# Performance work log

Measured on AMD Instinct MI355X. Metric: run time of the kernel, lower is better.

## Reference

```python
import math
import jax
import jax.numpy as jnp
from jax import lax
import numpy as np

D_MODEL = 1024
BATCH = 4
SEQ = 4096
DEPTH = 1
DEC_BATCH = 32
DEC_SEQ = 8
PAST_LEN = 16384
PAGE_SIZE = 128

D_FF = 2816
D_SSM = 2 * D_MODEL
SSD_HEAD_DIM = 64
SSD_HEADS = D_SSM // SSD_HEAD_DIM
SSD_GROUPS = 4
D_STATE = 128
D_CONV = 4
CONV_DIM = D_SSM + 2 * SSD_GROUPS * D_STATE
SSD_CHUNK = 128
ATT_HEAD_DIM = 64
ATT_HEADS = D_MODEL // ATT_HEAD_DIM
KV_HEADS = 4
Q_PER_KV = ATT_HEADS // KV_HEADS
ATT_DIM = ATT_HEADS * ATT_HEAD_DIM
KV_DIM = KV_HEADS * ATT_HEAD_DIM
Q_BLOCK = 128
IN_DIM = D_SSM + CONV_DIM + SSD_HEADS + ATT_DIM + 2 * KV_DIM + ATT_HEADS + 2 * D_MODEL
RMS_EPS = 1e-6


def rmsnorm(x, w):
    xf = x.astype(jnp.float32)
    y = xf * lax.rsqrt(jnp.mean(xf * xf, axis=-1, keepdims=True) + RMS_EPS)
    return (y * w.astype(jnp.float32)).astype(x.dtype)


def swiglu(x, w_gate, w_up, w_down):
    return (jax.nn.silu(x @ w_gate) * (x @ w_up)) @ w_down


def split_combined(proj):
    sizes = [D_SSM, CONV_DIM, SSD_HEADS, ATT_DIM, KV_DIM, KV_DIM, ATT_HEADS, D_MODEL, D_MODEL]
    offsets = [int(o) for o in np.cumsum(sizes)[:-1]]
    return jnp.split(proj, offsets, axis=-1)


def causal_conv(xbc, conv_prev, conv_w, conv_b):
    L = xbc.shape[1]
    xa = jnp.concatenate([conv_prev.astype(xbc.dtype), xbc], axis=1)
    y = conv_b + sum(xa[:, j:j + L] * conv_w[j] for j in range(D_CONV))
    return jax.nn.silu(y), xa[:, L:]


def ssd_scan(xh, dt, A, Bm, Cm, h0):
    f32 = jnp.float32
    b, L, nh, hp = xh.shape
    r = nh // SSD_GROUPS
    Q = min(SSD_CHUNK, L)
    pad = (-L) % Q
    x = xh.astype(f32)
    Bf = Bm.astype(f32)
    Cf = Cm.astype(f32)
    if pad:
        pw = ((0, 0), (0, pad), (0, 0), (0, 0))
        x = jnp.pad(x, pw)
        Bf = jnp.pad(Bf, pw)
        Cf = jnp.pad(Cf, pw)
        dt = jnp.pad(dt, ((0, 0), (0, pad), (0, 0)))
    nc = (L + pad) // Q
    x = x.reshape(b, nc, Q, SSD_GROUPS, r, hp)
    dtc = dt.reshape(b, nc, Q, SSD_GROUPS, r)
    Bc = Bf.reshape(b, nc, Q, SSD_GROUPS, D_STATE)
    Cc = Cf.reshape(b, nc, Q, SSD_GROUPS, D_STATE)
    a = dtc * A.reshape(SSD_GROUPS, r)
    acs = jnp.cumsum(a, axis=2)
    xdt = x * dtc[..., None]
    causal = jnp.tril(jnp.ones((Q, Q), dtype=bool))
    seg = acs[:, :, :, None] - acs[:, :, None, :]
    decay = jnp.exp(jnp.where(causal[None, None, :, :, None, None], seg, -jnp.inf))
    cb = jnp.einsum('bclgn,bcsgn->bclsg', Cc, Bc)
    y_diag = jnp.einsum('bclsgr,bcsgrp->bclgrp', cb[..., None] * decay, xdt)
    states = jnp.einsum('bclgn,bclgr,bclgrp->bcgrpn', Bc, jnp.exp(acs[:, :, -1:] - acs), xdt)
    chunk_decay = jnp.exp(acs[:, :, -1])

    def step(h, inp):
        dec, st = inp
        return dec[..., None, None] * h + st, h

    h_init = h0.astype(f32).reshape(b, SSD_GROUPS, r, hp, D_STATE)
    h_fin, h_prev = lax.scan(step, h_init, (jnp.moveaxis(chunk_decay, 1, 0), jnp.moveaxis(states, 1, 0)))
    h_prev = jnp.moveaxis(h_prev, 0, 1)
    y_off = jnp.einsum('bclgn,bcgrpn,bclgr->bclgrp', Cc, h_prev, jnp.exp(acs))
    y = (y_diag + y_off).reshape(b, nc * Q, nh, hp)[:, :L]
    return y, h_fin.reshape(b, nh, hp, D_STATE).astype(h0.dtype)


def ssd_branch(z, xbc, dt_raw, conv_prev, h0, p):
    b, L, _ = z.shape
    xc, conv_new = causal_conv(xbc, conv_prev, p['conv_w'], p['conv_b'])
    xs, Bm, Cm = jnp.split(xc, [D_SSM, D_SSM + SSD_GROUPS * D_STATE], axis=-1)
    xh = xs.reshape(b, L, SSD_HEADS, SSD_HEAD_DIM)
    Bm = Bm.reshape(b, L, SSD_GROUPS, D_STATE)
    Cm = Cm.reshape(b, L, SSD_GROUPS, D_STATE)
    dt = jax.nn.softplus(dt_raw.astype(jnp.float32) + p['dt_bias'].astype(jnp.float32))
    A = -jnp.exp(p['a_log'].astype(jnp.float32))
    y, h_new = ssd_scan(xh, dt, A, Bm, Cm, h0)
    y = y + p['d_skip'].astype(jnp.float32)[:, None] * xh.astype(jnp.float32)
    yg = y.reshape(b, L, D_SSM) * jax.nn.silu(z.astype(jnp.float32))
    yg = yg.reshape(b, L, SSD_GROUPS, D_SSM // SSD_GROUPS)
    yg = yg * lax.rsqrt(jnp.mean(yg * yg, axis=-1, keepdims=True) + RMS_EPS)
    yg = yg.reshape(b, L, D_SSM) * p['ssd_norm'].astype(jnp.float32)
    return yg.astype(z.dtype), h_new, conv_new


def fox_block(q, k, v, c_q, c_k, q_pos):
    s = jnp.einsum('bqkgd,bskd->bkgqs', q, k).astype(jnp.float32) * (ATT_HEAD_DIM ** -0.5)
    bias = jnp.transpose(c_q, (0, 2, 3, 1))[..., :, None] - jnp.transpose(c_k, (0, 2, 3, 1))[..., None, :]
    mask = jnp.arange(k.shape[1])[None, :] <= q_pos[:, None]
    s = jnp.where(mask, s + bias, -jnp.inf)
    prob = jax.nn.softmax(s, axis=-1)
    return jnp.einsum('bkgqs,bskd->bqkgd', prob.astype(v.dtype), v)


def fox_attention(q, k_all, v_all, logf_all):
    b, T = q.shape[:2]
    S = k_all.shape[1]
    past = S - T
    c = jnp.cumsum(logf_all.astype(jnp.float32), axis=1).reshape(b, S, KV_HEADS, Q_PER_KV)
    c_q = c[:, past:]
    qg = q.reshape(b, T, KV_HEADS, Q_PER_KV, ATT_HEAD_DIM)
    pos = past + jnp.arange(T)
    if T > Q_BLOCK and T % Q_BLOCK == 0:
        nb = T // Q_BLOCK
        qb = jnp.moveaxis(qg.reshape(b, nb, Q_BLOCK, KV_HEADS, Q_PER_KV, ATT_HEAD_DIM), 1, 0)
        cb = jnp.moveaxis(c_q.reshape(b, nb, Q_BLOCK, KV_HEADS, Q_PER_KV), 1, 0)
        o = lax.map(lambda blk: fox_block(blk[0], k_all, v_all, blk[1], c, blk[2]),
                    (qb, cb, pos.reshape(nb, Q_BLOCK)))
        o = jnp.moveaxis(o, 0, 1)
    else:
        o = fox_block(qg, k_all, v_all, c_q, c, pos)
    return o.reshape(b, T, ATT_DIM)


def trunk_layer(x, conv_prev, h0, past, p):
    b, L, _ = x.shape
    h = x + 0.5 * swiglu(rmsnorm(x, p['ffn1_norm']), p['ffn1_w_gate'], p['ffn1_w_up'], p['ffn1_w_down'])
    xn = rmsnorm(h, p['mix_norm'])
    z, xbc, dt_raw, q, k, v, f_raw, g_ssd, g_att = split_combined(xn @ p['w_in'])
    y_ssd, h_new, conv_new = ssd_branch(z, xbc, dt_raw, conv_prev, h0, p)
    q = rmsnorm(q.reshape(b, L, ATT_HEADS, ATT_HEAD_DIM), p['q_norm'])
    k = rmsnorm(k.reshape(b, L, KV_HEADS, ATT_HEAD_DIM), p['k_norm'])
    v = v.reshape(b, L, KV_HEADS, ATT_HEAD_DIM)
    logf = jax.nn.log_sigmoid(f_raw.astype(jnp.float32) + p['b_f'].astype(jnp.float32))
    if past is None:
        k_all, v_all, logf_all = k, v, logf
    else:
        k_past, v_past, logf_past = past
        k_all = jnp.concatenate([k_past.astype(k.dtype), k], axis=1)
        v_all = jnp.concatenate([v_past.astype(v.dtype), v], axis=1)
        logf_all = jnp.concatenate([logf_past.astype(jnp.float32), logf], axis=1)
    y_att = fox_attention(q, k_all, v_all, logf_all)
    merged = (jax.nn.sigmoid(g_ssd) * (y_ssd @ p['w_ssd_proj'])
              + jax.nn.sigmoid(g_att) * (y_att @ p['w_attn_proj']))
    h = h + merged @ p['w_out']
    h = h + 0.5 * swiglu(rmsnorm(h, p['ffn2_norm']), p['ffn2_w_gate'], p['ffn2_w_up'], p['ffn2_w_down'])
    return h, (k, v, logf, h_new, conv_new)


def setup_inputs(seed: int = 0) -> dict:
    key = jax.random.key(seed)
    ks = jax.random.split(key, 40)
    f32 = jnp.float32

    def nrm(k, shape, scale):
        return scale * jax.random.normal(k, shape, f32)

    n_pages = PAST_LEN // PAGE_SIZE
    n_used = DEC_BATCH * n_pages
    n_pool = n_used + max(1, n_used // 4)
    u = jax.random.uniform(ks[10], (DEPTH, SSD_HEADS), f32)
    dt0 = jnp.exp(u * (math.log(0.1) - math.log(0.001)) + math.log(0.001))
    return {
        'x_prompt': nrm(ks[0], (BATCH, SEQ, D_MODEL), 1.0),
        'x_sample': nrm(ks[1], (DEC_BATCH, DEC_SEQ, D_MODEL), 1.0),
        'cache_k': nrm(ks[2], (DEPTH, n_pool, PAGE_SIZE, KV_HEADS, ATT_HEAD_DIM), 1.0),
        'cache_v': nrm(ks[3], (DEPTH, n_pool, PAGE_SIZE, KV_HEADS, ATT_HEAD_DIM), 1.0),
        'cache_logf': jax.nn.log_sigmoid(3.0 + nrm(ks[4], (DEPTH, n_pool, PAGE_SIZE, ATT_HEADS), 1.0)),
        'state_ssm': nrm(ks[5], (DEPTH, DEC_BATCH, SSD_HEADS, SSD_HEAD_DIM, D_STATE), 0.1),
        'state_conv': nrm(ks[6], (DEPTH, DEC_BATCH, D_CONV - 1, CONV_DIM), 1.0),
        'page_table': jax.random.permutation(ks[7], n_pool)[:n_used].reshape(DEC_BATCH, n_pages).astype(jnp.int32),
        'ffn1_norm': 1.0 + nrm(ks[8], (DEPTH, D_MODEL), 0.02),
        'ffn1_w_gate': nrm(ks[9], (DEPTH, D_MODEL, D_FF), D_MODEL ** -0.5),
        'ffn1_w_up': nrm(ks[11], (DEPTH, D_MODEL, D_FF), D_MODEL ** -0.5),
        'ffn1_w_down': nrm(ks[12], (DEPTH, D_FF, D_MODEL), D_FF ** -0.5),
        'mix_norm': 1.0 + nrm(ks[13], (DEPTH, D_MODEL), 0.02),
        'w_in': nrm(ks[14], (DEPTH, D_MODEL, IN_DIM), D_MODEL ** -0.5),
        'conv_w': nrm(ks[15], (DEPTH, D_CONV, CONV_DIM), D_CONV ** -0.5),
        'conv_b': nrm(ks[16], (DEPTH, CONV_DIM), 0.01),
        'dt_bias': dt0 + jnp.log(-jnp.expm1(-dt0)),
        'a_log': jnp.log(jax.random.uniform(ks[17], (DEPTH, SSD_HEADS), f32, minval=1.0, maxval=16.0)),
        'd_skip': 1.0 + nrm(ks[18], (DEPTH, SSD_HEADS), 0.1),
        'ssd_norm': 1.0 + nrm(ks[19], (DEPTH, D_SSM), 0.02),
        'q_norm': 1.0 + nrm(ks[20], (DEPTH, ATT_HEAD_DIM), 0.02),
        'k_norm': 1.0 + nrm(ks[21], (DEPTH, ATT_HEAD_DIM), 0.02),
        'b_f': 3.0 + nrm(ks[22], (DEPTH, ATT_HEADS), 0.5),
        'w_ssd_proj': nrm(ks[23], (DEPTH, D_SSM, D_MODEL), D_SSM ** -0.5),
        'w_attn_proj': nrm(ks[24], (DEPTH, ATT_DIM, D_MODEL), ATT_DIM ** -0.5),
        'w_out': nrm(ks[25], (DEPTH, D_MODEL, D_MODEL), D_MODEL ** -0.5),
        'ffn2_norm': 1.0 + nrm(ks[26], (DEPTH, D_MODEL), 0.02),
        'ffn2_w_gate': nrm(ks[27], (DEPTH, D_MODEL, D_FF), D_MODEL ** -0.5),
        'ffn2_w_up': nrm(ks[28], (DEPTH, D_MODEL, D_FF), D_MODEL ** -0.5),
        'ffn2_w_down': nrm(ks[29], (DEPTH, D_FF, D_MODEL), D_FF ** -0.5),
    }


def reference(x_prompt, x_sample, cache_k, cache_v, cache_logf, state_ssm, state_conv, page_table,
              ffn1_norm, ffn1_w_gate, ffn1_w_up, ffn1_w_down, mix_norm, w_in, conv_w, conv_b,
# ... rest of the reference not shown
```

## Files before the change

kernel.hip:

```cpp
#include <hip/hip_runtime.h>
#include <cstdio>
#include <cstdint>
constexpr int NWAVES = 8;
constexpr int DMODEL = 1024, NBATCH = 4, SEQ = 4096, MP = NBATCH * SEQ, DECB = 32, DECS = 8, MS = DECB * DECS, MT = MP + MS;
constexpr int DFF = 2816, DSSM = 2048, SH = 32, SP = 64, SG = 4, SN = 128, CONVD = 3072, CHUNK = 128, NCHUNK = SEQ / CHUNK;
constexpr int AH = 16, KVH = 4, HD = 64, KVD = 256, INDIM = 8752, NWIN = 35 * 256;
constexpr int PAST = 16384, PAGE = 128, NPAGES = 128;
constexpr size_t O_YP = 0, O_YS = O_YP + (size_t)MP * 1024, O_KP = O_YS + (size_t)MS * 1024, O_VP = O_KP + (size_t)MP * 256, O_LFP = O_VP + (size_t)MP * 256,
    O_SSMP = O_LFP + (size_t)MP * 16, O_CONVP = O_SSMP + (size_t)NBATCH * SH * SP * SN, O_KS = O_CONVP + (size_t)NBATCH * 3 * CONVD, O_VS = O_KS + (size_t)MS * 256,
    O_LFS = O_VS + (size_t)MS * 256, O_SSMS = O_LFS + (size_t)MS * 16, O_CONVS = O_SSMS + (size_t)DECB * SH * SP * SN, O_END = O_CONVS + (size_t)DECB * 3 * CONVD;
static_assert(O_END == 35594240, "d_out map");
constexpr size_t al256(size_t x) { return (x + 255) & ~(size_t)255; }
constexpr size_t WS_CTL = 0, CTL_ZERO_BYTES = 1u << 20;
constexpr int CW_BAR = 4096, CW_Q4 = 8192, CW_QMAX2 = 8256, CW_KMAX2 = 8320;
constexpr size_t CTL_SSQH = 256 * 1024, CTL_SSQH2 = 512 * 1024;
constexpr size_t WS_PAR = al256(WS_CTL + CTL_ZERO_BYTES);
constexpr int PAR_QN = 0, PAR_KN = 64, PAR_DTB = 128, PAR_BF = 160, PAR_ALOG = 192, PAR_DSKIP = 224, PAR_END = 256;
constexpr size_t WS_SSQX = al256(WS_PAR + 4096);
constexpr size_t WS_WGU1 = al256(WS_SSQX + (size_t)MT * 8);
constexpr size_t WS_WD1 = al256(WS_WGU1 + (size_t)5632 * 1024 * 2);
constexpr size_t WS_WIN = al256(WS_WD1 + (size_t)1024 * 2816 * 2);
constexpr size_t WS_WSP = al256(WS_WIN + (size_t)NWIN * 1024 * 2);
constexpr size_t WS_WAP = al256(WS_WSP + (size_t)1024 * 2048 * 2);
constexpr size_t WS_WO = al256(WS_WAP + (size_t)1024 * 1024 * 2);
// ... 65 lines not shown
        const int nig = WGM * nN, gid = wgid / nig, fm = gid * WGM, gsz = (nM - fm) < WGM ? (nM - fm) : WGM;
        u.pm = fm + ((wgid % nig) % gsz); u.pn = (wgid % nig) / gsz; return true;
    }
    __device__ __forceinline__ void a_ready(const Unit&) const {}
    __device__ __forceinline__ void done(const Unit&) const {}
};

__device__ __forceinline__ unsigned cvt_pk_bf16(float lo, float hi) { unsigned r; asm volatile("v_cvt_pk_bf16_f32 %0, %1, %2" : "=v"(r) : "v"(lo), "v"(hi)); return r; }
typedef float f32x2 __attribute__((ext_vector_type(2)));
constexpr float RMS_EPS_F = 1e-6f;
constexpr float LOG2E_F = 1.4426950408889634f;
constexpr float ATT_C2 = 0.125f * 1.4426950408889634f;
constexpr int MPROMPT = 16384;
__device__ __forceinline__ float sigmoid_f(float x) { return __builtin_amdgcn_rcpf(1.f + __builtin_amdgcn_exp2f(-LOG2E_F * x)); }
__device__ __forceinline__ float silu_f(float x) { return x * sigmoid_f(x); }
__device__ __forceinline__ float softplus_f(float x) { return fmaxf(x, 0.f) + log1pf(expf(-fabsf(x))); }
__device__ __forceinline__ float logsigmoid_f(float x) { return fminf(x, 0.f) - log1pf(expf(-fabsf(x))); }
__device__ __forceinline__ float bf2f(unsigned short b) { return __uint_as_float((unsigned)b << 16); }
__device__ __forceinline__ u32x4 pack8(const f32x4 a, const f32x4 b) { u32x4 w; w.x = cvt_pk_bf16(a[0], a[1]); w.y = cvt_pk_bf16(a[2], a[3]); w.z = cvt_pk_bf16(b[0], b[1]); w.w = cvt_pk_bf16(b[2], b[3]); return w; }
__device__ __forceinline__ void unpack8(const u32x4 w, f32x4& a, f32x4& b) {
    a[0] = __uint_as_float(w.x << 16); a[1] = __uint_as_float(w.x & 0xffff0000u); a[2] = __uint_as_float(w.y << 16); a[3] = __uint_as_float(w.y & 0xffff0000u);
    b[0] = __uint_as_float(w.z << 16); b[1] = __uint_as_float(w.z & 0xffff0000u); b[2] = __uint_as_float(w.w << 16); b[3] = __uint_as_float(w.w & 0xffff0000u); }

constexpr float ACT_F8_SCALE = 4.f, WD_F8_SCALE = 64.f, H2_F8_SCALE = 16.f, WGU_F8_SCALE = 32.f;
__device__ __forceinline__ u32x2 pack8_f8(f32x4 a, f32x4 b, float sc) { int w0 = 0, w1 = 0;
    a = a * sc; b = b * sc;
#pragma unroll
    for (int e = 0; e < 4; ++e) { a[e] = __builtin_amdgcn_fmed3f(a[e], -448.f, 448.f); b[e] = __builtin_amdgcn_fmed3f(b[e], -448.f, 448.f); }
    w0 = __builtin_amdgcn_cvt_pk_fp8_f32(a[0], a[1], w0, false); w0 = __builtin_amdgcn_cvt_pk_fp8_f32(a[2], a[3], w0, true);
    w1 = __builtin_amdgcn_cvt_pk_fp8_f32(b[0], b[1], w1, false); w1 = __builtin_amdgcn_cvt_pk_fp8_f32(b[2], b[3], w1, true);
    u32x2 w; w.x = (unsigned)w0; w.y = (unsigned)w1; return w; }
template <bool F8, bool F8IN = false> struct EpiSwigluT {
    static constexpr bool PERM = true, AFTER_DRAIN = false, FP8 = F8IN;
    bf16_t* O; const ssq_t* ssq; float inv;
    __device__ __forceinline__ void operator()(const f32x4 (&acc)[2][2][4][2], const Unit& u, int wr, int wc, int fr, int fq) const {
        constexpr int ldc = 2816;
        const int row0 = u.pm * BM + wr * 64 + fr, col0 = u.pn * HALF + wc * 32 + 8 * fq;
        const bool f8 = F8 && (u.pm < MPROMPT / BM);
#pragma unroll
        for (int ai = 0; ai < 2; ++ai)
#pragma unroll
            for (int m = 0; m < 4; ++m) { const int row = row0 + ai * HALF + m * 16; const float rs = rsqrtf(ssq_ld(ssq, row) * (1.f / 1024.f) + RMS_EPS_F) * inv;
                f32x4 o[2];
#pragma unroll
                for (int n = 0; n < 2; ++n)
#pragma unroll
                    for (int e = 0; e < 4; ++e) o[n][e] = silu_f(acc[ai][0][m][n][e] * rs) * (acc[ai][1][m][n][e] * rs);
                if (f8) *(u32x2*)((unsigned char*)O + (size_t)row * ldc + col0) = pack8_f8(o[0], o[1], ACT_F8_SCALE);
                else *(u32x4*)(O + (size_t)row * ldc + col0) = pack8(o[0], o[1]); }
    }
};
using EpiSwiglu = EpiSwigluT<false>;
template <bool F8IN, bool OUT8 = false> struct EpiResidT {
    static constexpr bool PERM = true, AFTER_DRAIN = false, FP8 = F8IN;
    const float* resF; const bf16_t* resB; float* outF; bf16_t* outB; ssq_t* ssq; float alpha;
    __device__ __forceinline__ void operator()(const f32x4 (&acc)[2][2][4][2], const Unit& u, int wr, int wc, int fr, int fq) const {
        const int row0 = u.pm * BM + wr * 64 + fr, col0 = u.pn * BM + wc * 32 + 8 * fq;
#pragma unroll
        for (int ai = 0; ai < 2; ++ai)
#pragma unroll
            for (int m = 0; m < 4; ++m) { const size_t row = (size_t)(row0 + ai * HALF + m * 16); float s = 0.f;
#pragma unroll
                for (int bj = 0; bj < 2; ++bj) { const int col = col0 + bj * HALF; f32x4 r0, r1;
                    if (resF) { r0 = *(const f32x4*)(resF + row * 1024 + col); r1 = *(const f32x4*)(resF + row * 1024 + col + 4); } else unpack8(*(const u32x4*)(resB + row * 1024 + col), r0, r1);
                    const f32x4 o0 = r0 + acc[ai][bj][m][0] * alpha, o1 = r1 + acc[ai][bj][m][1] * alpha;
                    if (outF) { *(f32x4*)(outF + row * 1024 + col) = o0; *(f32x4*)(outF + row * 1024 + col + 4) = o1; }
                    if (outB) *(u32x4*)(outB + row * 1024 + col) = pack8(o0, o1);
                    if constexpr (OUT8) *(u32x2*)((unsigned char*)outB + (WS_H2F8 - WS_XB) + row * 1024 + col) = pack8_f8(o0, o1, H2_F8_SCALE);
                    s += (o0[0] * o0[0] + o0[1] * o0[1]) + (o0[2] * o0[2] + o0[3] * o0[3]) + (o1[0] * o1[0] + o1[1] * o1[1]) + (o1[2] * o1[2] + o1[3] * o1[3]); }
                if (ssq) { s += __shfl_xor(s, 16); s += __shfl_xor(s, 32); if (fq == 0) __hip_atomic_fetch_add(ssq + row, ssq_fx(s), __ATOMIC_RELAXED, __HIP_MEMORY_SCOPE_AGENT); } }
    }
};
using EpiResid = EpiResidT<false>;
struct EpiGateMul {
    static constexpr bool PERM = true, AFTER_DRAIN = false, FP8 = false;
    const bf16_t* G; bf16_t* MPb;
    __device__ __forceinline__ void operator()(const f32x4 (&acc)[2][2][4][2], const Unit& u, int wr, int wc, int fr, int fq) const {
        const int row0 = u.pm * BM + wr * 64 + fr, col0 = u.pn * BM + wc * 32 + 8 * fq;
#pragma unroll
        for (int ai = 0; ai < 2; ++ai)
#pragma unroll
            for (int m = 0; m < 4; ++m) { const size_t row = (size_t)(row0 + ai * HALF + m * 16);
#pragma unroll
                for (int bj = 0; bj < 2; ++bj) { const int col = col0 + bj * HALF; f32x4 g0, g1; unpack8(*(const u32x4*)(G + row * 1024 + col), g0, g1);
                    *(u32x4*)(MPb + row * 1024 + col) = pack8(g0 * acc[ai][bj][m][0], g1 * acc[ai][bj][m][1]); } }
    }
};
struct EpiGateAdd {
    static constexpr bool PERM = true, AFTER_DRAIN = false, FP8 = false;
    const bf16_t* G; const bf16_t* MPb; bf16_t* O;
    __device__ __forceinline__ void operator()(const f32x4 (&acc)[2][2][4][2], const Unit& u, int wr, int wc, int fr, int fq) const {
        const int row0 = u.pm * BM + wr * 64 + fr, col0 = u.pn * BM + wc * 32 + 8 * fq;
#pragma unroll
        for (int ai = 0; ai < 2; ++ai)
#pragma unroll
            for (int m = 0; m < 4; ++m) { const size_t row = (size_t)(row0 + ai * HALF + m * 16);
#pragma unroll
                for (int bj = 0; bj < 2; ++bj) { const int col = col0 + bj * HALF; f32x4 g0, g1, p0, p1; unpack8(*(const u32x4*)(G + row * 1024 + col), g0, g1); unpack8(*(const u32x4*)(MPb + row * 1024 + col), p0, p1);
                    *(u32x4*)(O + row * 1024 + col) = pack8(p0 + g0 * acc[ai][bj][m][0], p1 + g1 * acc[ai][bj][m][1]); } }
    }
};
struct EpiWin {
    static constexpr bool PERM = true, AFTER_DRAIN = false, FP8 = false;
    unsigned char* ws; float* dout;
    __device__ __forceinline__ void operator()(const f32x4 (&acc)[2][2][4][2], const Unit& u, int wr, int wc, int fr, int fq) const {
        const ssq_t* ssq = (const ssq_t*)(ws + WS_CTL + CTL_SSQH);
        bf16_t *Z = (bf16_t*)(ws + WS_Z), *XBC = (bf16_t*)(ws + WS_XBC), *Q = (bf16_t*)(ws + WS_Q), *K = (bf16_t*)(ws + WS_K), *V = (bf16_t*)(ws + WS_V), *GS = (bf16_t*)(ws + WS_GS), *GA = (bf16_t*)(ws + WS_GA);
        float *DT = (float*)(ws + WS_DT), *LOGF = (float*)(ws + WS_LOGF);
        float *koP = dout + O_KP, *koS = dout + O_KS, *voP = dout + O_VP, *voS = dout + O_VS, *lfP = dout + O_LFP, *lfS = dout + O_LFS;
        const float *qn = (const float*)(ws + WS_PAR) + PAR_QN, *kn = (const float*)(ws + WS_PAR) + PAR_KN, *dtb = (const float*)(ws + WS_PAR) + PAR_DTB, *bf = (const float*)(ws + WS_PAR) + PAR_BF;
        const int row0 = u.pm * BM + wr * 64 + fr, pn = u.pn;
        if (pn < 20 || (pn >= 25 && pn < 34)) {
            bf16_t* O; int ldc, cb; int mode = 0;
            if (pn < 8) { O = Z; ldc = 2048; cb = pn * BM; } else if (pn < 20) { O = XBC; ldc = 3072; cb = (pn - 8) * BM; }
            else if (pn == 25) { O = V; ldc = 256; cb = 0; mode = 2; } else if (pn < 30) { O = GS; ldc = 1024; cb = (pn - 26) * BM; mode = 1; } else { O = GA; ldc = 1024; cb = (pn - 30) * BM; mode = 1; }
            const int col0 = cb + wc * 32 + 8 * fq;
#pragma unroll
            for (int ai = 0; ai < 2; ++ai)
#pragma unroll
                for (int m = 0; m < 4; ++m) { const int row = row0 + ai * HALF + m * 16; const float rs = rsqrtf(ssq_ld(ssq, row) * (1.f / 1024.f) + RMS_EPS_F);
#pragma unroll
                    for (int bj = 0; bj < 2; ++bj) { f32x4 v0 = acc[ai][bj][m][0] * rs, v1 = acc[ai][bj][m][1] * rs; const int col = col0 + bj * HALF;
                        if (mode == 1) {
#pragma unroll
                            for (int e = 0; e < 4; ++e) { v0[e] = sigmoid_f(v0[e]); v1[e] = sigmoid_f(v1[e]); } }
                        if (mode == 2) { float* vo = (row < MPROMPT) ? voP + (size_t)row * 256 : voS + (size_t)(row - MPROMPT) * 256; *(f32x4*)(vo + col) = v0; *(f32x4*)(vo + col + 4) = v1; }
                        *(u32x4*)(O + (size_t)row * ldc + col) = pack8(v0, v1); } }
        } else if (pn < 25) {
            const bool isk = (pn == 24); const int head = isk ? wc : 4 * (pn - 20) + wc; const float* gw = isk ? kn : qn; const float sc = isk ? 1.f : ATT_C2;
            f32x4 g[2][2]; float nmax = 0.f;
#pragma unroll
            for (int bj = 0; bj < 2; ++bj)
#pragma unroll
                for (int n = 0; n < 2; ++n) g[bj][n] = *(const f32x4*)(gw + 32 * bj + 8 * fq + 4 * n) * sc;
#pragma unroll
            for (int ai = 0; ai < 2; ++ai)
#pragma unroll
                for (int m = 0; m < 4; ++m) { const int row = row0 + ai * HALF + m * 16; const float rs = rsqrtf(ssq_ld(ssq, row) * (1.f / 1024.f) + RMS_EPS_F);
                    f32x4 v[2][2]; float s = 0.f;
#pragma unroll
                    for (int bj = 0; bj < 2; ++bj)
#pragma unroll
                        for (int n = 0; n < 2; ++n) { v[bj][n] = acc[ai][bj][m][n] * rs; s += (v[bj][n][0] * v[bj][n][0] + v[bj][n][1] * v[bj][n][1]) + (v[bj][n][2] * v[bj][n][2] + v[bj][n][3] * v[bj][n][3]); }
                    s += __shfl_xor(s, 16); s += __shfl_xor(s, 32);
                    const float r = rsqrtf(s * (1.f / 64.f) + RMS_EPS_F);
                    float nn = 0.f;
#pragma unroll
                    for (int bj = 0; bj < 2; ++bj) { const f32x4 o0 = v[bj][0] * r * g[bj][0], o1 = v[bj][1] * r * g[bj][1]; const int col = head * 64 + 32 * bj + 8 * fq;
                        { f32x4 q0, q1; unpack8(pack8(o0, o1), q0, q1); nn += (q0[0] * q0[0] + q0[1] * q0[1]) + (q0[2] * q0[2] + q0[3] * q0[3]) + (q1[0] * q1[0] + q1[1] * q1[1]) + (q1[2] * q1[2] + q1[3] * q1[3]); }
                        if (isk) { float* ko = (row < MPROMPT) ? koP + (size_t)row * 256 : koS + (size_t)(row - MPROMPT) * 256; *(f32x4*)(ko + col) = o0; *(f32x4*)(ko + col + 4) = o1;
                                   *(u32x4*)(K + (size_t)row * 256 + col) = pack8(o0, o1); }
                        else *(u32x4*)(Q + (size_t)row * 1024 + col) = pack8(o0, o1); }
                    nn += __shfl_xor(nn, 16); nn += __shfl_xor(nn, 32); nmax = fmaxf(nmax, nn); }
            nmax = fmaxf(nmax, __shfl_xor(nmax, 1)); nmax = fmaxf(nmax, __shfl_xor(nmax, 2)); nmax = fmaxf(nmax, __shfl_xor(nmax, 4)); nmax = fmaxf(nmax, __shfl_xor(nmax, 8));
            if (fr == 0 && fq == 0) __hip_atomic_fetch_max((unsigned*)(ws + WS_CTL) + (isk ? CW_KMAX2 : CW_QMAX2), __float_as_uint(nmax), __ATOMIC_RELAXED, __HIP_MEMORY_SCOPE_AGENT);
        } else {
            if (wc == 0) {
                const f32x4 b0 = *(const f32x4*)(dtb + 8 * fq), b1 = *(const f32x4*)(dtb + 8 * fq + 4);
#pragma unroll
                for (int ai = 0; ai < 2; ++ai)
#pragma unroll
                    for (int m = 0; m < 4; ++m) { const int row = row0 + ai * HALF + m * 16; const float rs = rsqrtf(ssq_ld(ssq, row) * (1.f / 1024.f) + RMS_EPS_F);
                        f32x4 v0 = acc[ai][0][m][0] * rs + b0, v1 = acc[ai][0][m][1] * rs + b1;
#pragma unroll
                        for (int e = 0; e < 4; ++e) { v0[e] = softplus_f(v0[e]); v1[e] = softplus_f(v1[e]); }
                        *(f32x4*)(DT + (size_t)row * 32 + 8 * fq) = v0; *(f32x4*)(DT + (size_t)row * 32 + 8 * fq + 4) = v1; }
            } else if (wc == 1 && fq < 2) {
                const f32x4 b0 = *(const f32x4*)(bf + 8 * fq), b1 = *(const f32x4*)(bf + 8 * fq + 4);
#pragma unroll
                for (int ai = 0; ai < 2; ++ai)
#pragma unroll
                    for (int m = 0; m < 4; ++m) { const int row = row0 + ai * HALF + m * 16; const float rs = rsqrtf(ssq_ld(ssq, row) * (1.f / 1024.f) + RMS_EPS_F);
                        f32x4 v0 = acc[ai][0][m][0] * rs + b0, v1 = acc[ai][0][m][1] * rs + b1;
#pragma unroll
                        for (int e = 0; e < 4; ++e) { v0[e] = logsigmoid_f(v0[e]); v1[e] = logsigmoid_f(v1[e]); }
                        float* lo = (row < MPROMPT) ? lfP + (size_t)row * 16 : lfS + (size_t)(row - MPROMPT) * 16;
                        *(f32x4*)(lo + 8 * fq) = v0; *(f32x4*)(lo + 8 * fq + 4) = v1;
                        *(f32x4*)(LOGF + (size_t)row * 16 + 8 * fq) = v0; *(f32x4*)(LOGF + (size_t)row * 16 + 8 * fq + 4) = v1; }
            }
        }
    }
};
template <class Epi, class Sched, bool ALIGN_EPI = false, bool SP2 = false>
__device__ __forceinline__ void gemm_phase(PG8_LAS unsigned char* lds, const Gemm g, const Sched& S, const Epi& E) {
    const int tid = threadIdx.x, wid = __builtin_amdgcn_readfirstlane(tid >> 6), lane = tid & 63, wr = wid >> 2, wc = wid & 3, fr = lane & 15, fq = lane >> 4;
    const int K = g.K, nt = K / BK;
    unsigned voffA[2], voffB[2];
#pragma unroll
    for (int i = 0; i < 2; ++i) { int R, C; stage_rc(tid * 16 + i * 8192, R, C); const int Rb = Epi::PERM ? ((R & ~31) + perm32(R & 31)) : R;
        voffA[i] = (unsigned)(R * K + C) * 2u; voffB[i] = (unsigned)(Rb * K + C) * 2u; }
    const size_t kstep = (size_t)(BK * 2);
    const size_t hstep = (size_t)HALF * K * 2;
    const size_t tstep = 2 * hstep;
    const unsigned ldsw = (unsigned)wid * 1024u;
    const int aoff = lds_byte(wr * 64 + fr, fq * 8), boff = lds_byte(wc * 32 + fr, fq * 8);
// ... 62 lines not shown
            PG8_LDA(At, 1, 1); PG8_STAGE(PG8_SB(1, 0), b3, voffB); PG8_STAGE(PG8_SB(1, 1), b3 + hstep, voffB); PG8_STAGE(PG8_SA(1, 0), a3, voffA);
            PG8_WAIT_V(8); PG8_WAIT_L(0); PG8_BAR; PG8_MMA(1, 0, At, B0); PG8_MMA(1, 1, At, B1); PG8_BAR; PG8_SCHED;
            } else {
            PG8_LDB(B0, 0, 0); PG8_SCHED; PG8_LDA(At, 0, 0); PG8_STAGE(PG8_SA(1, 1), a1 + hstep, voffA);
            PG8_WAIT_L(8); PG8_BAR; PG8_WAIT_L(0); PG8_MMA(0, 0, At, B0); PG8_BAR; PG8_SCHED;
            PG8_LDB(B1, 0, 1); PG8_STAGE(PG8_SB(0, 0), b2, voffB);
            PG8_BAR; PG8_WAIT_L(0); PG8_MMA(0, 1, At, B1); PG8_BAR;
            PG8_LDA(At, 0, 1); PG8_STAGE(PG8_SA(0, 0), a2, voffA);
            PG8_BAR; PG8_WAIT_L(0); PG8_MMA(1, 0, At, B0); PG8_BAR; PG8_SCHED;
            PG8_STAGE(PG8_SB(0, 1), b2 + hstep, voffB);
            PG8_WAIT_V(6); PG8_BAR; PG8_MMA(1, 1, At, B1); PG8_BAR;
            PG8_LDB(B0, 1, 0); PG8_SCHED; PG8_LDA(At, 1, 0); PG8_STAGE(PG8_SA(0, 1), a2 + hstep, voffA);
            PG8_WAIT_L(8); PG8_BAR; PG8_WAIT_L(0); PG8_MMA(0, 0, At, B0); PG8_BAR; PG8_SCHED;
            PG8_LDB(B1, 1, 1); PG8_STAGE(PG8_SB(1, 0), b3, voffB);
            PG8_BAR; PG8_WAIT_L(0); PG8_MMA(0, 1, At, B1); PG8_BAR;
            PG8_LDA(At, 1, 1); PG8_STAGE(PG8_SA(1, 0), a3, voffA);
            PG8_BAR; PG8_WAIT_L(0); PG8_MMA(1, 0, At, B0); PG8_BAR; PG8_SCHED;
            PG8_STAGE(PG8_SB(1, 1), b3 + hstep, voffB);
            PG8_WAIT_V(6); PG8_BAR; PG8_MMA(1, 1, At, B1); PG8_BAR;
            }
        }
        if constexpr (ALIGN_EPI) { if (wr == 0) PG8_BAR; }
        if constexpr (Epi::FP8) asm volatile("s_nop 15\n\ts_nop 15" ::: "memory");
        if constexpr (!Epi::AFTER_DRAIN) { E(acc, cur, wr, wc, fr, fq); S.done(cur); }
        if (!has_next) break;
#pragma unroll
        for (int a = 0; a < 2; ++a)
#pragma unroll
            for (int b = 0; b < 2; ++b)
#pragma unroll
                for (int m = 0; m < 4; ++m)
#pragma unroll
                    for (int n = 0; n < 2; ++n) acc[a][b][m][n] = (f32x4){0.f, 0.f, 0.f, 0.f};
        cur = nxt; cA = nA; cB = nB; ++ui;
        if constexpr (ALIGN_EPI) { if (wr == 1) PG8_BAR; }
    }
    PG8_WAIT_V(0);
    if constexpr (!ALIGN_EPI) { if (wr == 0) PG8_BAR; }
    PG8_BAR;
    if constexpr (Epi::AFTER_DRAIN) { E.fused(acc, cur, wr, wc, fr, fq, lds, wid, lane); S.done(cur); }
#undef PG8_SA
#undef PG8_SB
#undef PG8_STAGE
#undef PG8_LDA
#undef PG8_LDB
#undef PG8_MMA
#undef PG8_WAIT_V
// ... 74 lines not shown
        const unsigned old = xb_add(&bar[XB_XSUB(b.x)], 1u);
        const unsigned gen = old / nloc;
        if (old + 1u == (gen + 1u) * nloc) {
            __builtin_amdgcn_fence(__ATOMIC_RELEASE, "agent");
            asm volatile("s_waitcnt vmcnt(0)" ::: "memory");
            const unsigned og = xb_add(&bar[XB_TOP], 1u);
            const unsigned tg = og / nx;
            if (og + 1u == (tg + 1u) * nx) xb_add(&bar[XB_TOPGEN], 1u);
            else XB_SPIN(xb_ld(&bar[XB_TOPGEN]) == tg, bar);
            __builtin_amdgcn_fence(__ATOMIC_ACQUIRE, "agent");
            xb_add(&bar[XB_XGEN(b.x)], 1u);
            asm volatile("s_waitcnt vmcnt(0)" ::: "memory");
        } else {
            XB_SPIN(xb_ld(&bar[XB_XGEN(b.x)]) == gen, bar);
            __builtin_amdgcn_fence(__ATOMIC_ACQUIRE, "agent");
            asm volatile("s_waitcnt vmcnt(0)" ::: "memory");
        }
    }
    __syncthreads();
}
struct MapPlain { const float* W; int N; __device__ __forceinline__ const float* operator()(int n, int& ld) const { ld = N; return W + n; } };
struct MapGU { const float* W; __device__ __forceinline__ const float* operator()(int n, int& ld) const { ld = DFF; const int pn = n >> 8, j = n & 127; return W + 128 * pn + j; } };
struct MapWin { const float* W; __device__ __forceinline__ const float* operator()(int n, int& ld) const { ld = INDIM; const int pn = n >> 8, ct = n & 255; int c;
        if (pn < 20) c = n;
        else if (pn < 25) { const int bj = ct >> 7, wc = (ct >> 5) & 3, j = ct & 31; c = (pn == 24 ? 6176 + 64 * wc : 5152 + 64 * (4 * (pn - 20) + wc)) + 32 * bj + j; }
        else if (pn == 25) c = 6432 + ct;
        else if (pn < 30) c = 6704 + (n - 26 * 256);
        else if (pn < 34) c = 7728 + (n - 30 * 256);
        else c = ct < 32 ? 5120 + ct : (ct < 48 ? 6688 + (ct - 32) : -1);
        return c < 0 ? nullptr : W + c; } };
template <class Map> __device__ __forceinline__ void p0_transpose_item(const Map& mp, const float* ksc, int K, bf16* WT, LAS float* scr, int kb, int nb, int lane, unsigned char* W8 = nullptr, float SC = 1.f) {
    const int k0 = 64 * kb, n0 = 64 * nb; int ld; const float* src = mp(n0 + lane, ld);
    float v[64];
#pragma unroll
    for (int i = 0; i < 64; ++i) v[i] = src ? src[(size_t)(k0 + i) * ld] : 0.f;
    const float sc = ksc ? ksc[k0 + lane] : 1.f;
#pragma unroll
    for (int i = 0; i < 64; ++i) scr[i * 65 + lane] = v[i] * __shfl(sc, i);
    LDS_WAIT(); asm volatile("" ::: "memory");
    const int c = lane & 7;
#pragma unroll
    for (int j = 0; j < 8; ++j) { const int n = (lane >> 3) + 8 * j; const LAS float* s = scr + (8 * c) * 65 + n;
        v4u o; o.x = pk2(s[0 * 65], s[1 * 65]); o.y = pk2(s[2 * 65], s[3 * 65]); o.z = pk2(s[4 * 65], s[5 * 65]); o.w = pk2(s[6 * 65], s[7 * 65]);
        if (WT) *(GAS v4u*)(WT + (size_t)(n0 + n) * K + k0 + 8 * c) = o;
        if (W8) { int w0 = 0, w1 = 0;
            w0 = __builtin_amdgcn_cvt_pk_fp8_f32(s[0 * 65] * SC, s[1 * 65] * SC, w0, false); w0 = __builtin_amdgcn_cvt_pk_fp8_f32(s[2 * 65] * SC, s[3 * 65] * SC, w0, true);
            w1 = __builtin_amdgcn_cvt_pk_fp8_f32(s[4 * 65] * SC, s[5 * 65] * SC, w1, false); w1 = __builtin_amdgcn_cvt_pk_fp8_f32(s[6 * 65] * SC, s[7 * 65] * SC, w1, true);
            v2u o8; o8.x = (unsigned)w0; o8.y = (unsigned)w1; *(GAS v2u*)(W8 + (size_t)(n0 + n) * K + k0 + 8 * c) = o8; } }
    LDS_WAIT(); asm volatile("" ::: "memory");
}
__device__ __forceinline__ void p0_row_to_bf16(const float* xrow, bf16* orow, pg8::ssq_t* ssq, int lane) {
// ... 974 lines not shown
```

Before: 1.551 ms.

## Batch epilogue residual/gate loads, hoist RMS scales, and coalesce input-projection stores

Epilogues now issue all residual or gate loads for a tile before doing the arithmetic, and compute the per-row RMS scale factors once up front instead of inside each loop. The input-projection weight column map is permuted so each wave owns 64 contiguous output columns. A ds_bpermute cross-lane exchange then lets each lane write full contiguous 16-byte rows, giving wider, more coalesced stores. The aim is to hide global-load latency and cut scattered store traffic, at the cost of more live registers and extra permute instructions. An unused PROBE_TWICE hook is also added.

```diff
diff --git a/kernel.hip b/kernel.hip
--- a/kernel.hip
+++ b/kernel.hip
@@ -111,6 +111,14 @@
     a[0] = __uint_as_float(w.x << 16); a[1] = __uint_as_float(w.x & 0xffff0000u); a[2] = __uint_as_float(w.y << 16); a[3] = __uint_as_float(w.y & 0xffff0000u);
     b[0] = __uint_as_float(w.z << 16); b[1] = __uint_as_float(w.z & 0xffff0000u); b[2] = __uint_as_float(w.w << 16); b[3] = __uint_as_float(w.w & 0xffff0000u); }
 
+__device__ __forceinline__ void cx8(const u32x4 w0, const u32x4 w1, int lane, u32x4& oA, u32x4& oB) {
+    const int p = lane & 7, r8 = lane >> 3, srcA = (16 * (p & 3) + r8) * 4, srcB = srcA + 32; const bool hi = p >= 4;
+#pragma unroll
+    for (int d = 0; d < 4; ++d) {
+        const unsigned a0 = (unsigned)__builtin_amdgcn_ds_bpermute(srcA, (int)w0[d]), a1 = (unsigned)__builtin_amdgcn_ds_bpermute(srcA, (int)w1[d]);
+        const unsigned b0 = (unsigned)__builtin_amdgcn_ds_bpermute(srcB, (int)w0[d]), b1 = (unsigned)__builtin_amdgcn_ds_bpermute(srcB, (int)w1[d]);
+        oA[d] = hi ? a1 : a0; oB[d] = hi ? b1 : b0; }
+}
 constexpr float ACT_F8_SCALE = 4.f, WD_F8_SCALE = 64.f, H2_F8_SCALE = 16.f, WGU_F8_SCALE = 32.f;
 __device__ __forceinline__ u32x2 pack8_f8(f32x4 a, f32x4 b, float sc) { int w0 = 0, w1 = 0;
     a = a * sc; b = b * sc;
@@ -120,16 +128,22 @@
     w1 = __builtin_amdgcn_cvt_pk_fp8_f32(b[0], b[1], w1, false); w1 = __builtin_amdgcn_cvt_pk_fp8_f32(b[2], b[3], w1, true);
     u32x2 w; w.x = (unsigned)w0; w.y = (unsigned)w1; return w; }
 template <bool F8, bool F8IN = false> struct EpiSwigluT {
-    static constexpr bool PERM = true, AFTER_DRAIN = false, FP8 = F8IN;
+    static constexpr bool PERM = true, AFTER_DRAIN = false, FP8 = F8IN, PROBE_TWICE = false;
     bf16_t* O; const ssq_t* ssq; float inv;
     __device__ __forceinline__ void operator()(const f32x4 (&acc)[2][2][4][2], const Unit& u, int wr, int wc, int fr, int fq) const {
         constexpr int ldc = 2816;
+        asm volatile("" : "+v"(fr), "+v"(fq));
         const int row0 = u.pm * BM + wr * 64 + fr, col0 = u.pn * HALF + wc * 32 + 8 * fq;
         const bool f8 = F8 && (u.pm < MPROMPT / BM);
+        float rsv[2][4];
 #pragma unroll
         for (int ai = 0; ai < 2; ++ai)
 #pragma unroll
-            for (int m = 0; m < 4; ++m) { const int row = row0 + ai * HALF + m * 16; const float rs = rsqrtf(ssq_ld(ssq, row) * (1.f / 1024.f) + RMS_EPS_F) * inv;
+            for (int m = 0; m < 4; ++m) rsv[ai][m] = rsqrtf(ssq_ld(ssq, row0 + ai * HALF + m * 16) * (1.f / 1024.f) + RMS_EPS_F) * inv;
+#pragma unroll
+        for (int ai = 0; ai < 2; ++ai)
+#pragma unroll
+            for (int m = 0; m < 4; ++m) { const int row = row0 + ai * HALF + m * 16; const float rs = rsv[ai][m];
                 f32x4 o[2];
 #pragma unroll
                 for (int n = 0; n < 2; ++n)
@@ -141,80 +155,124 @@
 };
 using EpiSwiglu = EpiSwigluT<false>;
 template <bool F8IN, bool OUT8 = false> struct EpiResidT {
-    static constexpr bool PERM = true, AFTER_DRAIN = false, FP8 = F8IN;
+    static constexpr bool PERM = true, AFTER_DRAIN = false, PROBE_TWICE = false, FP8 = F8IN;
     const float* resF; const bf16_t* resB; float* outF; bf16_t* outB; ssq_t* ssq; float alpha;
     __device__ __forceinline__ void operator()(const f32x4 (&acc)[2][2][4][2], const Unit& u, int wr, int wc, int fr, int fq) const {
         const int row0 = u.pm * BM + wr * 64 + fr, col0 = u.pn * BM + wc * 32 + 8 * fq;
-#pragma unroll
-        for (int ai = 0; ai < 2; ++ai)
-#pragma unroll
-            for (int m = 0; m < 4; ++m) { const size_t row = (size_t)(row0 + ai * HALF + m * 16); float s = 0.f;
-#pragma unroll
-                for (int bj = 0; bj < 2; ++bj) { const int col = col0 + bj * HALF; f32x4 r0, r1;
-                    if (resF) { r0 = *(const f32x4*)(resF + row * 1024 + col); r1 = *(const f32x4*)(resF + row * 1024 + col + 4); } else unpack8(*(const u32x4*)(resB + row * 1024 + col), r0, r1);
-                    const f32x4 o0 = r0 + acc[ai][bj][m][0] * alpha, o1 = r1 + acc[ai][bj][m][1] * alpha;
-                    if (outF) { *(f32x4*)(outF + row * 1024 + col) = o0; *(f32x4*)(outF + row * 1024 + col + 4) = o1; }
-                    if (outB) *(u32x4*)(outB + row * 1024 + col) = pack8(o0, o1);
-                    if constexpr (OUT8) *(u32x2*)((unsigned char*)outB + (WS_H2F8 - WS_XB) + row * 1024 + col) = pack8_f8(o0, o1, H2_F8_SCALE);
-                    s += (o0[0] * o0[0] + o0[1] * o0[1]) + (o0[2] * o0[2] + o0[3] * o0[3]) + (o1[0] * o1[0] + o1[1] * o1[1]) + (o1[2] * o1[2] + o1[3] * o1[3]); }
-                if (ssq) { s += __shfl_xor(s, 16); s += __shfl_xor(s, 32); if (fq == 0) __hip_atomic_fetch_add(ssq + row, ssq_fx(s), __ATOMIC_RELAXED, __HIP_MEMORY_SCOPE_AGENT); } }
+        if (resF) {
+#pragma unroll
+            for (int am = 0; am < 4; ++am) { const int ai = am >> 1; f32x4 rr[4][2][2];
+#pragma unroll
+                for (int m = 2 * (am & 1); m < 2 * (am & 1) + 2; ++m)
+#pragma unroll
+                    for (int bj = 0; bj < 2; ++bj) { const float* rp = resF + (size_t)(row0 + ai * HALF + m * 16) * 1024 + col0 + bj * HALF; rr[m][bj][0] = *(const f32x4*)rp; rr[m][bj][1] = *(const f32x4*)(rp + 4); }
+#pragma unroll
+                for (int m = 2 * (am & 1); m < 2 * (am & 1) + 2; ++m) { const size_t row = (size_t)(row0 + ai * HALF + m * 16); float s = 0.f;
+#pragma unroll
+                    for (int bj = 0; bj < 2; ++bj) { const int col = col0 + bj * HALF;
+                        const f32x4 o0 = rr[m][bj][0] + acc[ai][bj][m][0] * alpha, o1 = rr[m][bj][1] + acc[ai][bj][m][1] * alpha;
+                        if (outF) { *(f32x4*)(outF + row * 1024 + col) = o0; *(f32x4*)(outF + row * 1024 + col + 4) = o1; }
+                        if (outB) *(u32x4*)(outB + row * 1024 + col) = pack8(o0, o1);
+                        if constexpr (OUT8) *(u32x2*)((unsigned char*)outB + (WS_H2F8 - WS_XB) + row * 1024 + col) = pack8_f8(o0, o1, H2_F8_SCALE);
+                        s += (o0[0] * o0[0] + o0[1] * o0[1]) + (o0[2] * o0[2] + o0[3] * o0[3]) + (o1[0] * o1[0] + o1[1] * o1[1]) + (o1[2] * o1[2] + o1[3] * o1[3]); }
+                    if (ssq) { s += __shfl_xor(s, 16); s += __shfl_xor(s, 32); if (fq == 0) __hip_atomic_fetch_add(ssq + row, ssq_fx(s), __ATOMIC_RELAXED, __HIP_MEMORY_SCOPE_AGENT); } } }
+        } else {
+#pragma unroll
+            for (int ai = 0; ai < 2; ++ai) { u32x4 rw[2][4][2];
+#pragma unroll
+                for (int m = 0; m < 4; ++m)
+#pragma unroll
+                    for (int bj = 0; bj < 2; ++bj) rw[ai][m][bj] = *(const u32x4*)(resB + (size_t)(row0 + ai * HALF + m * 16) * 1024 + col0 + bj * HALF);
+#pragma unroll
+                for (int m = 0; m < 4; ++m) { const size_t row = (size_t)(row0 + ai * HALF + m * 16); float s = 0.f;
+#pragma unroll
+                    for (int bj = 0; bj < 2; ++bj) { const int col = col0 + bj * HALF; f32x4 r0, r1; unpack8(rw[ai][m][bj], r0, r1);
+                        const f32x4 o0 = r0 + acc[ai][bj][m][0] * alpha, o1 = r1 + acc[ai][bj][m][1] * alpha;
+                        if (outF) { *(f32x4*)(outF + row * 1024 + col) = o0; *(f32x4*)(outF + row * 1024 + col + 4) = o1; }
+                        if (outB) *(u32x4*)(outB + row * 1024 + col) = pack8(o0, o1);
+                        if constexpr (OUT8) *(u32x2*)((unsigned char*)outB + (WS_H2F8 - WS_XB) + row * 1024 + col) = pack8_f8(o0, o1, H2_F8_SCALE);
+                        s += (o0[0] * o0[0] + o0[1] * o0[1]) + (o0[2] * o0[2] + o0[3] * o0[3]) + (o1[0] * o1[0] + o1[1] * o1[1]) + (o1[2] * o1[2] + o1[3] * o1[3]); }
+                    if (ssq) { s += __shfl_xor(s, 16); s += __shfl_xor(s, 32); if (fq == 0) __hip_atomic_fetch_add(ssq + row, ssq_fx(s), __ATOMIC_RELAXED, __HIP_MEMORY_SCOPE_AGENT); } } }
+        }
     }
 };
 using EpiResid = EpiResidT<false>;
 struct EpiGateMul {
-    static constexpr bool PERM = true, AFTER_DRAIN = false, FP8 = false;
+    static constexpr bool PERM = true, AFTER_DRAIN = false, FP8 = false, PROBE_TWICE = false;
     const bf16_t* G; bf16_t* MPb;
     __device__ __forceinline__ void operator()(const f32x4 (&acc)[2][2][4][2], const Unit& u, int wr, int wc, int fr, int fq) const {
         const int row0 = u.pm * BM + wr * 64 + fr, col0 = u.pn * BM + wc * 32 + 8 * fq;
+        u32x4 gw[2][4][2];
 #pragma unroll
         for (int ai = 0; ai < 2; ++ai)
 #pragma unroll
+            for (int m = 0; m < 4; ++m)
+#pragma unroll
+                for (int bj = 0; bj < 2; ++bj) gw[ai][m][bj] = *(const u32x4*)(G + (size_t)(row0 + ai * HALF + m * 16) * 1024 + col0 + bj * HALF);
+#pragma unroll
+        for (int ai = 0; ai < 2; ++ai)
+#pragma unroll
             for (int m = 0; m < 4; ++m) { const size_t row = (size_t)(row0 + ai * HALF + m * 16);
 #pragma unroll
-                for (int bj = 0; bj < 2; ++bj) { const int col = col0 + bj * HALF; f32x4 g0, g1; unpack8(*(const u32x4*)(G + row * 1024 + col), g0, g1);
+                for (int bj = 0; bj < 2; ++bj) { const int col = col0 + bj * HALF; f32x4 g0, g1; unpack8(gw[ai][m][bj], g0, g1);
                     *(u32x4*)(MPb + row * 1024 + col) = pack8(g0 * acc[ai][bj][m][0], g1 * acc[ai][bj][m][1]); } }
     }
 };
 struct EpiGateAdd {
-    static constexpr bool PERM = true, AFTER_DRAIN = false, FP8 = false;
+    static constexpr bool PERM = true, AFTER_DRAIN = false, FP8 = false, PROBE_TWICE = false;
     const bf16_t* G; const bf16_t* MPb; bf16_t* O;
     __device__ __forceinline__ void operator()(const f32x4 (&acc)[2][2][4][2], const Unit& u, int wr, int wc, int fr, int fq) const {
         const int row0 = u.pm * BM + wr * 64 + fr, col0 = u.pn * BM + wc * 32 + 8 * fq;
 #pragma unroll
-        for (int ai = 0; ai < 2; ++ai)
+        for (int ai = 0; ai < 2; ++ai) { u32x4 gw[4][2], pw[4][2];
+#pragma unroll
+            for (int m = 0; m < 4; ++m)
+#pragma unroll
+                for (int bj = 0; bj < 2; ++bj) { const size_t off = (size_t)(row0 + ai * HALF + m * 16) * 1024 + col0 + bj * HALF; gw[m][bj] = *(const u32x4*)(G + off); pw[m][bj] = *(const u32x4*)(MPb + off); }
 #pragma unroll
             for (int m = 0; m < 4; ++m) { const size_t row = (size_t)(row0 + ai * HALF + m * 16);
 #pragma unroll
-                for (int bj = 0; bj < 2; ++bj) { const int col = col0 + bj * HALF; f32x4 g0, g1, p0, p1; unpack8(*(const u32x4*)(G + row * 1024 + col), g0, g1); unpack8(*(const u32x4*)(MPb + row * 1024 + col), p0, p1);
-                    *(u32x4*)(O + row * 1024 + col) = pack8(p0 + g0 * acc[ai][bj][m][0], p1 + g1 * acc[ai][bj][m][1]); } }
+                for (int bj = 0; bj < 2; ++bj) { const int col = col0 + bj * HALF; f32x4 g0, g1, p0, p1; unpack8(gw[m][bj], g0, g1); unpack8(pw[m][bj], p0, p1);
+                    *(u32x4*)(O + row * 1024 + col) = pack8(p0 + g0 * acc[ai][bj][m][0], p1 + g1 * acc[ai][bj][m][1]); } } }
     }
 };
 struct EpiWin {
-    static constexpr bool PERM = true, AFTER_DRAIN = false, FP8 = false;
+    static constexpr bool PERM = true, AFTER_DRAIN = false, FP8 = false, PROBE_TWICE = false;
     unsigned char* ws; float* dout;
     __device__ __forceinline__ void operator()(const f32x4 (&acc)[2][2][4][2], const Unit& u, int wr, int wc, int fr, int fq) const {
+        asm volatile("" : "+v"(fr), "+v"(fq));
         const ssq_t* ssq = (const ssq_t*)(ws + WS_CTL + CTL_SSQH);
         bf16_t *Z = (bf16_t*)(ws + WS_Z), *XBC = (bf16_t*)(ws + WS_XBC), *Q = (bf16_t*)(ws + WS_Q), *K = (bf16_t*)(ws + WS_K), *V = (bf16_t*)(ws + WS_V), *GS = (bf16_t*)(ws + WS_GS), *GA = (bf16_t*)(ws + WS_GA);
         float *DT = (float*)(ws + WS_DT), *LOGF = (float*)(ws + WS_LOGF);
         float *koP = dout + O_KP, *koS = dout + O_KS, *voP = dout + O_VP, *voS = dout + O_VS, *lfP = dout + O_LFP, *lfS = dout + O_LFS;
         const float *qn = (const float*)(ws + WS_PAR) + PAR_QN, *kn = (const float*)(ws + WS_PAR) + PAR_KN, *dtb = (const float*)(ws + WS_PAR) + PAR_DTB, *bf = (const float*)(ws + WS_PAR) + PAR_BF;
         const int row0 = u.pm * BM + wr * 64 + fr, pn = u.pn;
+        float rsv[2][4];
+#pragma unroll
+        for (int ai = 0; ai < 2; ++ai)
+#pragma unroll
+            for (int m = 0; m < 4; ++m) rsv[ai][m] = rsqrtf(ssq_ld(ssq, row0 + ai * HALF + m * 16) * (1.f / 1024.f) + RMS_EPS_F);
         if (pn < 20 || (pn >= 25 && pn < 34)) {
             bf16_t* O; int ldc, cb; int mode = 0;
             if (pn < 8) { O = Z; ldc = 2048; cb = pn * BM; } else if (pn < 20) { O = XBC; ldc = 3072; cb = (pn - 8) * BM; }
             else if (pn == 25) { O = V; ldc = 256; cb = 0; mode = 2; } else if (pn < 30) { O = GS; ldc = 1024; cb = (pn - 26) * BM; mode = 1; } else { O = GA; ldc = 1024; cb = (pn - 30) * BM; mode = 1; }
-            const int col0 = cb + wc * 32 + 8 * fq;
+            const int col0 = cb + wc * 64 + 8 * fq;
+            const int lane = 16 * fq + fr, colx = cb + wc * 64 + 8 * (lane & 7), rowx = u.pm * BM + wr * 64 + (lane >> 3);
 #pragma unroll
             for (int ai = 0; ai < 2; ++ai)
 #pragma unroll
-                for (int m = 0; m < 4; ++m) { const int row = row0 + ai * HALF + m * 16; const float rs = rsqrtf(ssq_ld(ssq, row) * (1.f / 1024.f) + RMS_EPS_F);
-#pragma unroll
-                    for (int bj = 0; bj < 2; ++bj) { f32x4 v0 = acc[ai][bj][m][0] * rs, v1 = acc[ai][bj][m][1] * rs; const int col = col0 + bj * HALF;
+                for (int m = 0; m < 4; ++m) { const int row = row0 + ai * HALF + m * 16; const float rs = rsv[ai][m];
+                    u32x4 w[2];
+#pragma unroll
+                    for (int bj = 0; bj < 2; ++bj) { f32x4 v0 = acc[ai][bj][m][0] * rs, v1 = acc[ai][bj][m][1] * rs; const int col = col0 + bj * 32;
                         if (mode == 1) {
 #pragma unroll
                             for (int e = 0; e < 4; ++e) { v0[e] = sigmoid_f(v0[e]); v1[e] = sigmoid_f(v1[e]); } }
                         if (mode == 2) { float* vo = (row < MPROMPT) ? voP + (size_t)row * 256 : voS + (size_t)(row - MPROMPT) * 256; *(f32x4*)(vo + col) = v0; *(f32x4*)(vo + col + 4) = v1; }
-                        *(u32x4*)(O + (size_t)row * ldc + col) = pack8(v0, v1); } }
+                        w[bj] = pack8(v0, v1); }
+                    u32x4 oA, oB; cx8(w[0], w[1], lane, oA, oB);
+                    const size_t ra = (size_t)(rowx + ai * HALF + m * 16);
+                    *(u32x4*)(O + ra * ldc + colx) = oA; *(u32x4*)(O + (ra + 8) * ldc + colx) = oB; }
         } else if (pn < 25) {
             const bool isk = (pn == 24); const int head = isk ? wc : 4 * (pn - 20) + wc; const float* gw = isk ? kn : qn; const float sc = isk ? 1.f : ATT_C2;
             f32x4 g[2][2]; float nmax = 0.f;
@@ -225,7 +283,7 @@
 #pragma unroll
             for (int ai = 0; ai < 2; ++ai)
 #pragma unroll
-                for (int m = 0; m < 4; ++m) { const int row = row0 + ai * HALF + m * 16; const float rs = rsqrtf(ssq_ld(ssq, row) * (1.f / 1024.f) + RMS_EPS_F);
+                for (int m = 0; m < 4; ++m) { const int row = row0 + ai * HALF + m * 16; const float rs = rsv[ai][m];
                     f32x4 v[2][2]; float s = 0.f;
 #pragma unroll
                     for (int bj = 0; bj < 2; ++bj)
@@ -249,7 +307,7 @@
 #pragma unroll
                 for (int ai = 0; ai < 2; ++ai)
 #pragma unroll
-                    for (int m = 0; m < 4; ++m) { const int row = row0 + ai * HALF + m * 16; const float rs = rsqrtf(ssq_ld(ssq, row) * (1.f / 1024.f) + RMS_EPS_F);
+                    for (int m = 0; m < 4; ++m) { const int row = row0 + ai * HALF + m * 16; const float rs = rsv[ai][m];
                         f32x4 v0 = acc[ai][0][m][0] * rs + b0, v1 = acc[ai][0][m][1] * rs + b1;
 #pragma unroll
                         for (int e = 0; e < 4; ++e) { v0[e] = softplus_f(v0[e]); v1[e] = softplus_f(v1[e]); }
@@ -259,7 +317,7 @@
 #pragma unroll
                 for (int ai = 0; ai < 2; ++ai)
 #pragma unroll
-                    for (int m = 0; m < 4; ++m) { const int row = row0 + ai * HALF + m * 16; const float rs = rsqrtf(ssq_ld(ssq, row) * (1.f / 1024.f) + RMS_EPS_F);
+                    for (int m = 0; m < 4; ++m) { const int row = row0 + ai * HALF + m * 16; const float rs = rsv[ai][m];
                         f32x4 v0 = acc[ai][0][m][0] * rs + b0, v1 = acc[ai][0][m][1] * rs + b1;
 #pragma unroll
                         for (int e = 0; e < 4; ++e) { v0[e] = logsigmoid_f(v0[e]); v1[e] = logsigmoid_f(v1[e]); }
@@ -368,7 +426,7 @@
         }
         if constexpr (ALIGN_EPI) { if (wr == 0) PG8_BAR; }
         if constexpr (Epi::FP8) asm volatile("s_nop 15\n\ts_nop 15" ::: "memory");
-        if constexpr (!Epi::AFTER_DRAIN) { E(acc, cur, wr, wc, fr, fq); S.done(cur); }
+        if constexpr (!Epi::AFTER_DRAIN) { E(acc, cur, wr, wc, fr, fq); if constexpr (Epi::PROBE_TWICE) { asm volatile("" ::: "memory"); E(acc, cur, wr, wc, fr, fq); } S.done(cur); }
         if (!has_next) break;
 #pragma unroll
         for (int a = 0; a < 2; ++a)
@@ -489,11 +547,12 @@
 struct MapPlain { const float* W; int N; __device__ __forceinline__ const float* operator()(int n, int& ld) const { ld = N; return W + n; } };
 struct MapGU { const float* W; __device__ __forceinline__ const float* operator()(int n, int& ld) const { ld = DFF; const int pn = n >> 8, j = n & 127; return W + 128 * pn + j; } };
 struct MapWin { const float* W; __device__ __forceinline__ const float* operator()(int n, int& ld) const { ld = INDIM; const int pn = n >> 8, ct = n & 255; int c;
-        if (pn < 20) c = n;
+        const int pl = 64 * ((ct >> 5) & 3) + 32 * (ct >> 7) + (ct & 31);
+        if (pn < 20) c = 256 * pn + pl;
         else if (pn < 25) { const int bj = ct >> 7, wc = (ct >> 5) & 3, j = ct & 31; c = (pn == 24 ? 6176 + 64 * wc : 5152 + 64 * (4 * (pn - 20) + wc)) + 32 * bj + j; }
-        else if (pn == 25) c = 6432 + ct;
-        else if (pn < 30) c = 6704 + (n - 26 * 256);
-        else if (pn < 34) c = 7728 + (n - 30 * 256);
+        else if (pn == 25) c = 6432 + pl;
+        else if (pn < 30) c = 6704 + 256 * (pn - 26) + pl;
+        else if (pn < 34) c = 7728 + 256 * (pn - 30) + pl;
         else c = ct < 32 ? 5120 + ct : (ct < 48 ? 6688 + (ct - 32) : -1);
         return c < 0 ? nullptr : W + c; } };
 template <class Map> __device__ __forceinline__ void p0_transpose_item(const Map& mp, const float* ksc, int K, bf16* WT, LAS float* scr, int kb, int nb, int lane, unsigned char* W8 = nullptr, float SC = 1.f) {
```

New measurement: 1.530 ms. No clear change (-1.4%).
